# Performance work log

Measured on AMD Instinct MI355X. Metric: run time of the kernel, lower is better.

## Reference

```python
"""One layer of a chunk-causal hybrid streaming-encoder trunk (Griffin-style gated parallel merge).

Inputs:
  x : (BATCH, SEQ, D_MODEL) float32 residual stream
  p : (DEPTH, BATCH, SEQ, PLE_DIM) float32 per-layer input embeddings
  learned parameters stacked over DEPTH (see setup_inputs)
Output:
  (BATCH, SEQ, D_MODEL) float32

Per layer:
  u = RMSNorm(h); z = u @ W_in (single combined projection, columns partitioned into
  SWA q/k/v, FoX q/k/v, FoX forget-gate logits, two per-channel branch gates)
  branch A: sliding-window GQA (window 128 = 2 chunks, block-causal chunk mask) with ALiBi
            and learned per-head attention sinks, computed in banded 128-query blocks
  branch B: forgetting attention (FoX): logits + cumsum(log f) decay bias, per-frame causal,
            swept over 128-query blocks
  each branch projected to D_MODEL, merged by sigmoid gates, one output projection, residual add
  squared-ReLU MLP (pre-RMSNorm), residual add
  per-layer embedding: h += sigmoid(RMSNorm(h) @ W_g) * (p[i] @ W_p)
Final RMSNorm.
"""
import jax, jax.numpy as jnp
from jax import lax
import numpy as np

D_MODEL = 1024
BATCH = 2
SEQ = 8192
DEPTH = 1

CHUNK = 64
PLE_DIM = 256
HEAD_DIM = 64
SWA_HEADS = 8
SWA_KV_HEADS = 2
SWA_GROUP = SWA_HEADS // SWA_KV_HEADS
WINDOW = 128
SWA_BLOCK = WINDOW
FOX_HEADS = 8
FOX_BLOCK = 128
D_FF = 4 * D_MODEL
N_BRANCH = 2
RMS_EPS = 1e-6

SWA_Q = SWA_HEADS * HEAD_DIM
SWA_KV = SWA_KV_HEADS * HEAD_DIM
FOX_W = FOX_HEADS * HEAD_DIM
GATE_W = N_BRANCH * D_MODEL
SPLIT_POINTS = tuple(np.cumsum([SWA_Q, SWA_KV, SWA_KV, FOX_W, FOX_W, FOX_W, FOX_HEADS]).tolist())
D_IN = SPLIT_POINTS[-1] + GATE_W


def alibi_slopes(n_heads):
    return jnp.asarray(np.array([2.0 ** (-8.0 * (h + 1) / n_heads) for h in range(n_heads)], dtype=np.float32))


def rms_norm(x, g):
    x32 = x.astype(jnp.float32)
    y = x32 * lax.rsqrt(jnp.mean(jnp.square(x32), axis=-1, keepdims=True) + RMS_EPS)
    return (y * g.astype(jnp.float32)).astype(x.dtype)


def sliding_window_attention(q, k, v, sinks):
    """q: (B,S,SWA_HEADS,hd); k,v: (B,S,SWA_KV_HEADS,hd); sinks: (SWA_HEADS,). Returns (B,S,SWA_Q)."""
    B, S = q.shape[0], q.shape[1]
    nb = S // SWA_BLOCK
    SB = SWA_BLOCK
    qb = q.reshape(B, nb, SB, SWA_KV_HEADS, SWA_GROUP, HEAD_DIM)
    kb = k.reshape(B, nb, SB, SWA_KV_HEADS, HEAD_DIM)
    vb = v.reshape(B, nb, SB, SWA_KV_HEADS, HEAD_DIM)

    def band(t):
        prev = jnp.pad(t[:, :-1], ((0, 0), (1, 0), (0, 0), (0, 0), (0, 0)))
        return jnp.concatenate([prev, t], axis=2)

    k_band, v_band = band(kb), band(vb)
    s = jnp.einsum('bnqkgd,bnskd->bnkgqs', qb, k_band).astype(jnp.float32) * (HEAD_DIM ** -0.5)

    qi = jnp.arange(SB)[:, None] + SB
    si = jnp.arange(2 * SB)[None, :]
    chunk_diff = qi // CHUNK - si // CHUNK
    band_ok = (chunk_diff >= 0) & (chunk_diff <= WINDOW // CHUNK)
    real_key = (jnp.arange(nb)[:, None, None] > 0) | (si >= SB)[None]
    mask = band_ok[None] & real_key

    slopes = alibi_slopes(SWA_HEADS).reshape(SWA_KV_HEADS, SWA_GROUP)
    alibi = -slopes[:, :, None, None] * jnp.abs(qi - si).astype(jnp.float32)
    s = jnp.where(mask[None, :, None, None], s + alibi[None, None], -jnp.inf)

    sink = jnp.broadcast_to(sinks.astype(jnp.float32).reshape(SWA_KV_HEADS, SWA_GROUP)[None, None, :, :, None, None],
                            s.shape[:-1] + (1,))
    probs = jax.nn.softmax(jnp.concatenate([s, sink], axis=-1), axis=-1)[..., :-1]
    out = jnp.einsum('bnkgqs,bnskd->bnqkgd', probs.astype(v.dtype), v_band)
    return out.reshape(B, S, SWA_Q)


def forgetting_attention(q, k, v, f_logit):
    """FoX: q,k,v (B,S,FOX_HEADS,hd); f_logit (B,S,FOX_HEADS). Per-frame causal. Returns (B,S,FOX_W)."""
    B, S = q.shape[0], q.shape[1]
    nb = S // FOX_BLOCK
    log_f = jax.nn.log_sigmoid(f_logit.astype(jnp.float32))
    c = jnp.cumsum(log_f, axis=1)
    c_k = c.transpose(0, 2, 1)
    kh = k.transpose(0, 2, 1, 3)
    vh = v.transpose(0, 2, 1, 3)
    q_blocks = q.reshape(B, nb, FOX_BLOCK, FOX_HEADS, HEAD_DIM).transpose(1, 0, 3, 2, 4)
    c_blocks = c.reshape(B, nb, FOX_BLOCK, FOX_HEADS).transpose(1, 0, 3, 2)
    k_pos = jnp.arange(S)
    scale = HEAD_DIM ** -0.5

    def one_block(args):
        qb, cq, n = args
        s = jnp.einsum('bhqd,bhsd->bhqs', qb, kh).astype(jnp.float32) * scale
        s = s + cq[..., None] - c_k[:, :, None, :]
        q_pos = n * FOX_BLOCK + jnp.arange(FOX_BLOCK)
        s = jnp.where((k_pos[None, :] <= q_pos[:, None])[None, None], s, -jnp.inf)
        probs = jax.nn.softmax(s, axis=-1)
        return jnp.einsum('bhqs,bhsd->bhqd', probs.astype(vh.dtype), vh)

    out = lax.map(one_block, (q_blocks, c_blocks, jnp.arange(nb, dtype=jnp.int32)))
    return out.transpose(1, 0, 3, 2, 4).reshape(B, S, FOX_W)


def setup_inputs(seed: int = 0) -> dict:
    key = jax.random.key(seed)
    ks = jax.random.split(key, 18)

    def dense(k, fan_in, fan_out):
        return jax.random.normal(k, (DEPTH, fan_in, fan_out), jnp.float32) * fan_in ** -0.5

    def gain(k, shape):
        return 1.0 + 0.02 * jax.random.normal(k, shape, jnp.float32)

    return {
        "x": jax.random.normal(ks[0], (BATCH, SEQ, D_MODEL), jnp.float32),
        "p": jax.random.normal(ks[1], (DEPTH, BATCH, SEQ, PLE_DIM), jnp.float32),
        "g_mix": gain(ks[2], (DEPTH, D_MODEL)),
        "w_in": dense(ks[3], D_MODEL, D_IN),
        "b_forget": 3.0 + 0.5 * jax.random.normal(ks[4], (DEPTH, FOX_HEADS), jnp.float32),
        "swa_sinks": 0.5 * jax.random.normal(ks[5], (DEPTH, SWA_HEADS), jnp.float32),
        "w_br_swa": dense(ks[6], SWA_Q, D_MODEL),
        "w_br_fox": dense(ks[7], FOX_W, D_MODEL),
        "w_mix_out": dense(ks[8], D_MODEL, D_MODEL),
        "g_mlp": gain(ks[9], (DEPTH, D_MODEL)),
        "w_ff1": dense(ks[10], D_MODEL, D_FF),
        "w_ff2": dense(ks[11], D_FF, D_MODEL),
        "g_ple": gain(ks[12], (DEPTH, D_MODEL)),
        "w_ple_gate": dense(ks[13], D_MODEL, D_MODEL),
        "w_ple_proj": dense(ks[14], PLE_DIM, D_MODEL),
        "g_final": gain(ks[15], (D_MODEL,)),
    }


def reference(x, p, g_mix, w_in, b_forget, swa_sinks, w_br_swa, w_br_fox, w_mix_out,
              g_mlp, w_ff1, w_ff2, g_ple, w_ple_gate, w_ple_proj, g_final):
    B, S = x.shape[0], x.shape[1]
    h = x
    for i in range(DEPTH):
        u = rms_norm(h, g_mix[i])
        z = u @ w_in[i]
        q_a, k_a, v_a, q_b, k_b, v_b, f_b, gate_logits = jnp.split(z, SPLIT_POINTS, axis=-1)
        y_a = sliding_window_attention(
            q_a.reshape(B, S, SWA_HEADS, HEAD_DIM),
            k_a.reshape(B, S, SWA_KV_HEADS, HEAD_DIM),
            v_a.reshape(B, S, SWA_KV_HEADS, HEAD_DIM),
            swa_sinks[i]) @ w_br_swa[i]
        y_b = forgetting_attention(
            q_b.reshape(B, S, FOX_HEADS, HEAD_DIM),
            k_b.reshape(B, S, FOX_HEADS, HEAD_DIM),
            v_b.reshape(B, S, FOX_HEADS, HEAD_DIM),
            f_b + b_forget[i]) @ w_br_fox[i]
        gates = jax.nn.sigmoid(gate_logits).reshape(B, S, N_BRANCH, D_MODEL)
        mixed = gates[:, :, 0] * y_a + gates[:, :, 1] * y_b
        h = h + mixed @ w_mix_out[i]
        u = rms_norm(h, g_mlp[i])
        h = h + jnp.square(jax.nn.relu(u @ w_ff1[i])) @ w_ff2[i]
        ple_gate = jax.nn.sigmoid(rms_norm(h, g_ple[i]) @ w_ple_gate[i])
        h = h + ple_gate * (p[i] @ w_ple_proj[i])
    return rms_norm(h, g_final)
```

## Files before the change

### kernel.hip

```cpp
#include <hip/hip_runtime.h>
#include <hip/hip_cooperative_groups.h>
#include <cstdio>
#include <cstdint>
__device__ __forceinline__ int fresh_lane() { int l; asm volatile("v_mbcnt_lo_u32_b32 %0, -1, 0\n\tv_mbcnt_hi_u32_b32 %0, -1, %0" : "=v"(l)); return l; }

namespace pg8 {

#define PG8_LAS __attribute__((address_space(3)))
typedef unsigned short bf16_t;
typedef short bf16x8 __attribute__((ext_vector_type(8)));
typedef float f32x4 __attribute__((ext_vector_type(4)));
typedef unsigned u32x4 __attribute__((ext_vector_type(4)));
constexpr int BM = 256, BK = 64, HALF = 128, HTB = HALF * BK * 2  , STAGE_BYTES = 8 * HTB, NXCD = 8, WGM = 8;

__host__ __device__ __forceinline__ int lds_byte(int r, int c) { const int st = (r >> 4) * 2 + (c >> 5), rr = r & 15, cc = c & 31, ob = rr * 64 + cc * 2; return st * 1024 + (ob ^ (((ob >> 9) & 1) << 5)); }
__host__ __device__ __forceinline__ void stage_rc(int b, int& R, int& C) { const int st = b / 1024, sb = b % 1024, swz = sb ^ (((sb >> 9) & 1) << 5); R = (st >> 1) * 16 + swz / 64; C = (st & 1) * 32 + (swz % 64) / 2; }
__host__ __device__ __forceinline__ int perm32(int rho) { const int n = rho >> 4, i = rho & 15; return 8 * (i >> 2) + 4 * n + (i & 3); }

struct Unit { int pm, pn; };
struct Gemm { const bf16_t* A; const bf16_t* Bt; int M, N, K, lda; };

struct StaticOrder {
    int nM, nN, nwg, G, c;
    __host__ __device__ void init(int M, int N, int G_, int c_) { nM = M / BM; nN = N / BM; nwg = nM * nN; G = G_; c = c_; }
    __host__ __device__ bool next(int i, Unit& u) const {
        const long L = (long)i * G + c; if (L >= nwg) return false;
        int wgid = (int)L; { const int q = nwg / NXCD, r = nwg % NXCD, xcd = wgid % NXCD, off = wgid / NXCD; wgid = (xcd < r ? xcd * (q + 1) : r * (q + 1) + (xcd - r) * q) + off; }
        const int nig = WGM * nN, gid = wgid / nig, fm = gid * WGM, gsz = (nM - fm) < WGM ? (nM - fm) : WGM;
        u.pm = fm + ((wgid % nig) % gsz); u.pn = (wgid % nig) / gsz; return true;
    }
    __device__ __forceinline__ void a_ready(const Unit&) const {}
    __device__ __forceinline__ void done(const Unit&) const {}
};

__device__ __forceinline__ unsigned cvt_pk_bf16(float lo, float hi) { unsigned r; asm volatile("v_cvt_pk_bf16_f32 %0, %1, %2" : "=v"(r) : "v"(lo), "v"(hi)); return r; }
typedef float f32x2 __attribute__((ext_vector_type(2)));
constexpr int ZP = 4352;
constexpr float C2F = 0.125f * 1.4426950408889634f;
__device__ __forceinline__ float sigmoidf_fast(float x) { return __builtin_amdgcn_rcpf(1.0f + __builtin_amdgcn_exp2f(-1.4426950408889634f * x)); }
__device__ __forceinline__ f32x4 bf4_lo(unsigned a, unsigned b) { return (f32x4){__uint_as_float(a << 16), __uint_as_float(a & 0xffff0000u), __uint_as_float(b << 16), __uint_as_float(b & 0xffff0000u)}; }
__device__ __forceinline__ u32x4 pack8(f32x4 v0, f32x4 v1) { u32x4 w; w.x = cvt_pk_bf16(v0[0], v0[1]); w.y = cvt_pk_bf16(v0[2], v0[3]); w.z = cvt_pk_bf16(v1[0], v1[1]); w.w = cvt_pk_bf16(v1[2], v1[3]); return w; }
__device__ __forceinline__ float rstd_from_stats(const float* st, int row) { const f32x4* s = (const f32x4*)(st + (size_t)row * 16); const f32x4 a = s[0], b = s[1], c = s[2], d = s[3];
    const float t = ((a[0] + a[1]) + (a[2] + a[3])) + ((b[0] + b[1]) + (b[2] + b[3])) + ((c[0] + c[1]) + (c[2] + c[3])) + ((d[0] + d[1]) + (d[2] + d[3])); return 1.0f / sqrtf(t * (1.0f / 1024.0f) + 1e-6f); }
#define EPI_ROWS(...) _Pragma("unroll") for (int ai = 0; ai < 2; ++ai) _Pragma("unroll") for (int m = 0; m < 4; ++m) { const int row = u.pm * BM + ai * HALF + wr * 64 + m * 16 + fr; __VA_ARGS__ asm volatile("" ::: "memory"); }
#define EPI_COLS(...) _Pragma("unroll") for (int bj = 0; bj < 2; ++bj) { const int col = u.pn * BM + bj * HALF + wc * 32 + 8 * fq; const f32x4 a0 = acc[ai][bj][m][0], a1 = acc[ai][bj][m][1]; __VA_ARGS__ }
struct EpiZ { static constexpr bool PERM = true, AFTER_DRAIN = false; bf16_t* Z; unsigned* NM;
    __device__ __forceinline__ void operator()(const f32x4 (&acc)[2][2][4][2], const Unit& u, int wr, int wc, int fr, int fq) const {
        const int pn = u.pn; const int mode = (pn >= 9) ? 2 : ((pn == 0 || pn == 1 || pn == 3 || pn == 4) ? 1 : 0);
        const bool nrm = (pn >= 3 && pn <= 6); float mx0 = 0.f, mx1 = 0.f;
        EPI_ROWS( bf16_t* rowp = Z + (size_t)row * ZP; EPI_COLS( f32x4 v0 = a0, v1 = a1;
            if (mode == 1) { v0 = v0 * C2F; v1 = v1 * C2F; }
            else if (mode == 2) { _Pragma("unroll") for (int e = 0; e < 4; ++e) { v0[e] = sigmoidf_fast(v0[e]); v1[e] = sigmoidf_fast(v1[e]); } }
            if (nrm) { float ss = ((v0[0] * v0[0] + v0[1] * v0[1]) + (v0[2] * v0[2] + v0[3] * v0[3])) + ((v1[0] * v1[0] + v1[1] * v1[1]) + (v1[2] * v1[2] + v1[3] * v1[3]));
                ss += __shfl_xor(ss, 16); ss += __shfl_xor(ss, 32); if (bj == 0) mx0 = fmaxf(mx0, ss); else mx1 = fmaxf(mx1, ss); }
            *(u32x4*)(rowp + col) = pack8(v0, v1); ) )
        if (nrm) {
#pragma unroll
            for (int o = 1; o < 16; o <<= 1) { mx0 = fmaxf(mx0, __shfl_xor(mx0, o)); mx1 = fmaxf(mx1, __shfl_xor(mx1, o)); }
            if (fr == 0 && fq == 0) {
                const int isk = (pn >= 5), cr = (pn - (isk ? 5 : 3)) * 4 + (wc >> 1), half = wc & 1;
                unsigned* b0 = isk ? NM + 1024 + ((u.pm >> 5) * 8 + cr) * 2 + half : NM + (u.pm * 8 + cr) * 2 + half;
                atomicMax(b0, __float_as_uint(mx0 * 1.0001f)); atomicMax(b0 + 4, __float_as_uint(mx1 * 1.0001f));
            } }
    } };
#define EPI_GROUP(NR, ...) _Pragma("unroll") for (int ai = 0; ai < 2; ++ai) _Pragma("unroll") for (int mg = 0; mg < 4; mg += NR) { __VA_ARGS__ asm volatile("" ::: "memory"); }
#define EPI_ROWOF(mm) (u.pm * BM + ai * HALF + wr * 64 + (mm) * 16 + fr)
#define EPI_COLOF(bj) (u.pn * BM + (bj) * HALF + wc * 32 + 8 * fq)
struct EpiT1 { static constexpr bool PERM = true, AFTER_DRAIN = false; const bf16_t* G; bf16_t* T;
    __device__ __forceinline__ void operator()(const f32x4 (&acc)[2][2][4][2], const Unit& u, int wr, int wc, int fr, int fq) const {
        EPI_GROUP(4, u32x4 g[4][2];
            _Pragma("unroll") for (int i = 0; i < 4; ++i) _Pragma("unroll") for (int bj = 0; bj < 2; ++bj) g[i][bj] = *(const u32x4*)(G + (size_t)EPI_ROWOF(mg + i) * ZP + EPI_COLOF(bj));
            _Pragma("unroll") for (int i = 0; i < 4; ++i) _Pragma("unroll") for (int bj = 0; bj < 2; ++bj)
                *(u32x4*)(T + (size_t)EPI_ROWOF(mg + i) * 1024 + EPI_COLOF(bj)) = pack8(acc[ai][bj][mg + i][0] * bf4_lo(g[i][bj].x, g[i][bj].y), acc[ai][bj][mg + i][1] * bf4_lo(g[i][bj].z, g[i][bj].w)); )
    } };
struct EpiMix { static constexpr bool PERM = true, AFTER_DRAIN = false; const bf16_t* G; const bf16_t* T; bf16_t* O;
    __device__ __forceinline__ void operator()(const f32x4 (&acc)[2][2][4][2], const Unit& u, int wr, int wc, int fr, int fq) const {
        EPI_GROUP(4, u32x4 g[4][2]; u32x4 t[4][2];
            _Pragma("unroll") for (int i = 0; i < 4; ++i) _Pragma("unroll") for (int bj = 0; bj < 2; ++bj) { g[i][bj] = *(const u32x4*)(G + (size_t)EPI_ROWOF(mg + i) * ZP + EPI_COLOF(bj));
                t[i][bj] = *(const u32x4*)(T + (size_t)EPI_ROWOF(mg + i) * 1024 + EPI_COLOF(bj)); }
            _Pragma("unroll") for (int i = 0; i < 4; ++i) _Pragma("unroll") for (int bj = 0; bj < 2; ++bj) {
                const f32x4 v0 = bf4_lo(t[i][bj].x, t[i][bj].y) + acc[ai][bj][mg + i][0] * bf4_lo(g[i][bj].x, g[i][bj].y), v1 = bf4_lo(t[i][bj].z, t[i][bj].w) + acc[ai][bj][mg + i][1] * bf4_lo(g[i][bj].z, g[i][bj].w);
                *(u32x4*)(O + (size_t)EPI_ROWOF(mg + i) * 1024 + EPI_COLOF(bj)) = pack8(v0, v1); } )
    } };
struct EpiRes { static constexpr bool PERM = true, AFTER_DRAIN = false; const float* base; float* out; bf16_t* hb; float* st;
    __device__ __forceinline__ void operator()(const f32x4 (&acc)[2][2][4][2], const Unit& u, int wr, int wc, int fr, int fq) const {
        EPI_GROUP(4, f32x4 b[4][2][2];
            _Pragma("unroll") for (int i = 0; i < 4; ++i) _Pragma("unroll") for (int bj = 0; bj < 2; ++bj) { const float* bp = base + (size_t)EPI_ROWOF(mg + i) * 1024 + EPI_COLOF(bj); b[i][bj][0] = *(const f32x4*)bp; b[i][bj][1] = *(const f32x4*)(bp + 4); }
            _Pragma("unroll") for (int i = 0; i < 4; ++i) { float ss = 0.f; const int row = EPI_ROWOF(mg + i);
                _Pragma("unroll") for (int bj = 0; bj < 2; ++bj) { const size_t off = (size_t)row * 1024 + EPI_COLOF(bj); const f32x4 h0 = b[i][bj][0] + acc[ai][bj][mg + i][0], h1 = b[i][bj][1] + acc[ai][bj][mg + i][1];
                    *(f32x4*)(out + off) = h0; *(f32x4*)(out + off + 4) = h1; *(u32x4*)(hb + off) = pack8(h0, h1);
                    ss += ((h0[0] * h0[0] + h0[1] * h0[1]) + (h0[2] * h0[2] + h0[3] * h0[3])) + ((h1[0] * h1[0] + h1[1] * h1[1]) + (h1[2] * h1[2] + h1[3] * h1[3])); }
                ss += __shfl_xor(ss, 16); ss += __shfl_xor(ss, 32); if (fq == 0) st[(size_t)row * 16 + u.pn * 4 + wc] = ss; } )
    } };
struct EpiRelu2 { static constexpr bool PERM = true, AFTER_DRAIN = false; const float* st; bf16_t* O;
    __device__ __forceinline__ void operator()(const f32x4 (&acc)[2][2][4][2], const Unit& u, int wr, int wc, int fr, int fq) const {
        float rsv[2][4];
        _Pragma("unroll") for (int ai = 0; ai < 2; ++ai) { _Pragma("unroll") for (int m = 0; m < 4; ++m) rsv[ai][m] = rstd_from_stats(st, u.pm * BM + ai * HALF + wr * 64 + m * 16 + fr);
            asm volatile("" : "+v"(rsv[ai][0]), "+v"(rsv[ai][1]), "+v"(rsv[ai][2]), "+v"(rsv[ai][3]) :: "memory"); }
        EPI_ROWS( const float rs = rsv[ai][m]; EPI_COLS( f32x4 v0 = a0 * rs, v1 = a1 * rs;
            _Pragma("unroll") for (int e = 0; e < 4; ++e) { const float x0 = fmaxf(v0[e], 0.f), x1 = fmaxf(v1[e], 0.f); v0[e] = x0 * x0; v1[e] = x1 * x1; }
            *(u32x4*)(O + (size_t)row * 4096 + col) = pack8(v0, v1); ) )
    } };
struct EpiPP { static constexpr bool PERM = true, AFTER_DRAIN = false; bf16_t* T;
    __device__ __forceinline__ void operator()(const f32x4 (&acc)[2][2][4][2], const Unit& u, int wr, int wc, int fr, int fq) const {
        EPI_ROWS( EPI_COLS( *(u32x4*)(T + (size_t)row * 1024 + col) = pack8(a0, a1); ) )
    } };
struct EpiPle { static constexpr bool PERM = true, AFTER_DRAIN = false; const float* st_in; const bf16_t* T; float* h; float* st;
    __device__ __forceinline__ void operator()(const f32x4 (&acc)[2][2][4][2], const Unit& u, int wr, int wc, int fr, int fq) const {
        float rsv[2][4];
        _Pragma("unroll") for (int ai = 0; ai < 2; ++ai) { _Pragma("unroll") for (int m = 0; m < 4; ++m) rsv[ai][m] = rstd_from_stats(st_in, u.pm * BM + ai * HALF + wr * 64 + m * 16 + fr);
            asm volatile("" : "+v"(rsv[ai][0]), "+v"(rsv[ai][1]), "+v"(rsv[ai][2]), "+v"(rsv[ai][3]) :: "memory"); }
        EPI_GROUP(2, f32x4 hv[2][2][2]; u32x4 tv[2][2];
            _Pragma("unroll") for (int i = 0; i < 2; ++i) _Pragma("unroll") for (int bj = 0; bj < 2; ++bj) { const size_t off = (size_t)EPI_ROWOF(mg + i) * 1024 + EPI_COLOF(bj);
                    hv[i][bj][0] = *(const f32x4*)(h + off); hv[i][bj][1] = *(const f32x4*)(h + off + 4); tv[i][bj] = *(const u32x4*)(T + off); }
            _Pragma("unroll") for (int i = 0; i < 2; ++i) { float ss = 0.f; const int row = EPI_ROWOF(mg + i); const float rs = rsv[ai][mg + i];
                _Pragma("unroll") for (int bj = 0; bj < 2; ++bj) { const size_t off = (size_t)row * 1024 + EPI_COLOF(bj);
                    f32x4 g0 = acc[ai][bj][mg + i][0] * rs, g1 = acc[ai][bj][mg + i][1] * rs; _Pragma("unroll") for (int e = 0; e < 4; ++e) { g0[e] = sigmoidf_fast(g0[e]); g1[e] = sigmoidf_fast(g1[e]); }
                    const f32x4 h0 = hv[i][bj][0] + g0 * bf4_lo(tv[i][bj].x, tv[i][bj].y), h1 = hv[i][bj][1] + g1 * bf4_lo(tv[i][bj].z, tv[i][bj].w);
                    *(f32x4*)(h + off) = h0; *(f32x4*)(h + off + 4) = h1;
                    ss += ((h0[0] * h0[0] + h0[1] * h0[1]) + (h0[2] * h0[2] + h0[3] * h0[3])) + ((h1[0] * h1[0] + h1[1] * h1[1]) + (h1[2] * h1[2] + h1[3] * h1[3])); }
                ss += __shfl_xor(ss, 16); ss += __shfl_xor(ss, 32); if (fq == 0) st[(size_t)row * 16 + u.pn * 4 + wc] = ss; } )
    } };

template <class Epi, class Sched, bool ALIGN_EPI = false, bool SP2 = false>
__device__ __forceinline__ void gemm_phase(PG8_LAS unsigned char* lds, const Gemm g, const Sched& S, const Epi& E, const int wave_s) {
    const int tid = wave_s * 64 + fresh_lane(), wid = wave_s, lane = tid & 63, wr = wid >> 2, wc = wid & 3, fr = lane & 15, fq = lane >> 4;
    const int K = g.K, nt = K / BK;
    unsigned voffA[2], voffB[2];
#pragma unroll
    for (int i = 0; i < 2; ++i) { int R, C; stage_rc(tid * 16 + i * 8192, R, C); const int Rb = Epi::PERM ? ((R & ~31) + perm32(R & 31)) : R;
        voffA[i] = (unsigned)(R * g.lda + C) * 2u; voffB[i] = (unsigned)(Rb * K + C) * 2u; }
    const size_t kstep = (size_t)(BK * 2);
    const size_t hstepA = (size_t)HALF * g.lda * 2, hstepB = (size_t)HALF * K * 2;
    const size_t tstepA = 2 * hstepA, tstepB = 2 * hstepB;
    const unsigned ldsw = (unsigned)wid * 1024u;
    const int aoff = lds_byte(wr * 64 + fr, fq * 8), boff = lds_byte(wc * 32 + fr, fq * 8);
#define PG8_SA(b, h) (((b) * 2 + (h)) * HTB)
#define PG8_SB(b, h) ((4 + (b) * 2 + (h)) * HTB)
#define PG8_STAGE(bufoff, gbase, voff) do { _Pragma("unroll") for (int _i = 0; _i < 2; ++_i) \
        __builtin_amdgcn_global_load_lds((const unsigned*)((const char*)(gbase) + (voff)[_i]), (PG8_LAS unsigned*)(lds + (bufoff) + ldsw + _i * 8192), 16, 0, 0); } while (0)
#define PG8_LDA(dst, b, h) do { _Pragma("unroll") for (int m = 0; m < 4; ++m) _Pragma("unroll") for (int k = 0; k < 2; ++k) dst[m][k] = *(const PG8_LAS bf16x8*)(lds + PG8_SA(b, h) + aoff + m * 2048 + k * 1024); } while (0)
#define PG8_LDB(dst, b, h) do { _Pragma("unroll") for (int n = 0; n < 2; ++n) _Pragma("unroll") for (int k = 0; k < 2; ++k) dst[n][k] = *(const PG8_LAS bf16x8*)(lds + PG8_SB(b, h) + boff + n * 2048 + k * 1024); } while (0)
#define PG8_MMA(ai, bj, At, Bt) do { __builtin_amdgcn_s_setprio(1); _Pragma("unroll") for (int m = 0; m < 4; ++m) _Pragma("unroll") for (int n = 0; n < 2; ++n) _Pragma("unroll") for (int k = 0; k < 2; ++k) \
        acc[ai][bj][m][n] = __builtin_amdgcn_mfma_f32_16x16x32_bf16(Bt[n][k], At[m][k], acc[ai][bj][m][n], 0, 0, 0); __builtin_amdgcn_s_setprio(0); } while (0)
#define PG8_WAIT_V(n) asm volatile("s_waitcnt vmcnt(" #n ")" ::: "memory")
#define PG8_WAIT_L(n) asm volatile("s_waitcnt lgkmcnt(" #n ")" ::: "memory")
#define PG8_BAR __builtin_amdgcn_s_barrier()
#define PG8_SCHED __builtin_amdgcn_sched_barrier(0)
    Unit cur, nxt; int ui = 0;
    if (!S.next(0, cur)) return;
    f32x4 acc[2][2][4][2];
#pragma unroll
    for (int a = 0; a < 2; ++a)
#pragma unroll
        for (int b = 0; b < 2; ++b)
#pragma unroll
            for (int m = 0; m < 4; ++m)
#pragma unroll
                for (int n = 0; n < 2; ++n) acc[a][b][m][n] = (f32x4){0.f, 0.f, 0.f, 0.f};
    bf16x8 At[4][2], B0[2][2], B1[2][2];
    const char* cA = (const char*)g.A + (size_t)cur.pm * tstepA; const char* cB = (const char*)g.Bt + (size_t)cur.pn * tstepB;
    S.a_ready(cur);
    if constexpr (SP2) {
        PG8_STAGE(PG8_SB(0, 0), cB, voffB); PG8_STAGE(PG8_SB(0, 1), cB + hstepB, voffB); PG8_STAGE(PG8_SA(0, 0), cA, voffA); PG8_STAGE(PG8_SA(0, 1), cA + hstepA, voffA);
        if (wr == 1) PG8_BAR;
        PG8_WAIT_V(2); PG8_BAR;
        PG8_STAGE(PG8_SB(1, 0), cB + kstep, voffB); PG8_STAGE(PG8_SA(1, 0), cA + kstep, voffA); PG8_STAGE(PG8_SB(1, 1), cB + hstepB + kstep, voffB);
        PG8_WAIT_V(6); PG8_BAR;
    } else {
        PG8_STAGE(PG8_SB(0, 0), cB, voffB); PG8_STAGE(PG8_SA(0, 0), cA, voffA); PG8_STAGE(PG8_SB(0, 1), cB + hstepB, voffB); PG8_STAGE(PG8_SA(0, 1), cA + hstepA, voffA);
        if (wr == 1) PG8_BAR;
        PG8_WAIT_V(4); PG8_BAR;
        PG8_STAGE(PG8_SB(1, 0), cB + kstep, voffB); PG8_STAGE(PG8_SA(1, 0), cA + kstep, voffA); PG8_STAGE(PG8_SB(1, 1), cB + hstepB + kstep, voffB);
        PG8_WAIT_V(6); PG8_BAR;
    }
    for (;;) {
        const bool has_next = S.next(ui + 1, nxt);
        const char* nA = has_next ? (const char*)g.A + (size_t)nxt.pm * tstepA : cA; const char* nB = has_next ? (const char*)g.Bt + (size_t)nxt.pn * tstepB : cB;
        for (int t = 0; t < nt; t += 2) {
            const bool last = (t == nt - 2);
            const char* a1 = cA + (size_t)(t + 1) * kstep;
            const char* a2 = last ? nA : cA + (size_t)(t + 2) * kstep; const char* b2 = last ? nB : cB + (size_t)(t + 2) * kstep;
            const char* a3 = a2 + kstep; const char* b3 = b2 + kstep;
            if (last && has_next) S.a_ready(nxt);
            if constexpr (SP2) {
            PG8_LDB(B0, 0, 0); PG8_LDB(B1, 0, 1); PG8_SCHED; PG8_LDA(At, 0, 0); PG8_STAGE(PG8_SA(1, 1), a1 + hstepA, voffA);
            PG8_WAIT_V(8); PG8_WAIT_L(0); PG8_BAR; PG8_MMA(0, 0, At, B0); PG8_MMA(0, 1, At, B1); PG8_BAR; PG8_SCHED;
            PG8_LDA(At, 0, 1); PG8_STAGE(PG8_SB(0, 0), b2, voffB); PG8_STAGE(PG8_SB(0, 1), b2 + hstepB, voffB); PG8_STAGE(PG8_SA(0, 0), a2, voffA);
            PG8_WAIT_V(8); PG8_WAIT_L(0); PG8_BAR; PG8_MMA(1, 0, At, B0); PG8_MMA(1, 1, At, B1); PG8_BAR; PG8_SCHED;
            PG8_LDB(B0, 1, 0); PG8_LDB(B1, 1, 1); PG8_SCHED; PG8_LDA(At, 1, 0); PG8_STAGE(PG8_SA(0, 1), a2 + hstepA, voffA);
            PG8_WAIT_V(8); PG8_WAIT_L(0); PG8_BAR; PG8_MMA(0, 0, At, B0); PG8_MMA(0, 1, At, B1); PG8_BAR; PG8_SCHED;
            PG8_LDA(At, 1, 1); PG8_STAGE(PG8_SB(1, 0), b3, voffB); PG8_STAGE(PG8_SB(1, 1), b3 + hstepB, voffB); PG8_STAGE(PG8_SA(1, 0), a3, voffA);
            PG8_WAIT_V(8); PG8_WAIT_L(0); PG8_BAR; PG8_MMA(1, 0, At, B0); PG8_MMA(1, 1, At, B1); PG8_BAR; PG8_SCHED;
            } else {
            PG8_LDB(B0, 0, 0); PG8_SCHED; PG8_LDA(At, 0, 0); PG8_STAGE(PG8_SA(1, 1), a1 + hstepA, voffA);
            PG8_WAIT_L(8); PG8_BAR; PG8_WAIT_L(0); PG8_MMA(0, 0, At, B0); PG8_BAR; PG8_SCHED;
            PG8_LDB(B1, 0, 1); PG8_STAGE(PG8_SB(0, 0), b2, voffB);
            PG8_BAR; PG8_WAIT_L(0); PG8_MMA(0, 1, At, B1); PG8_BAR;
            PG8_LDA(At, 0, 1); PG8_STAGE(PG8_SA(0, 0), a2, voffA);
            PG8_BAR; PG8_WAIT_L(0); PG8_MMA(1, 0, At, B0); PG8_BAR; PG8_SCHED;
            PG8_STAGE(PG8_SB(0, 1), b2 + hstepB, voffB);
            PG8_WAIT_V(6); PG8_BAR; PG8_MMA(1, 1, At, B1); PG8_BAR;
            PG8_LDB(B0, 1, 0); PG8_SCHED; PG8_LDA(At, 1, 0); PG8_STAGE(PG8_SA(0, 1), a2 + hstepA, voffA);
            PG8_WAIT_L(8); PG8_BAR; PG8_WAIT_L(0); PG8_MMA(0, 0, At, B0); PG8_BAR; PG8_SCHED;
            PG8_LDB(B1, 1, 1); PG8_STAGE(PG8_SB(1, 0), b3, voffB);
            PG8_BAR; PG8_WAIT_L(0); PG8_MMA(0, 1, At, B1); PG8_BAR;
            PG8_LDA(At, 1, 1); PG8_STAGE(PG8_SA(1, 0), a3, voffA);
            PG8_BAR; PG8_WAIT_L(0); PG8_MMA(1, 0, At, B0); PG8_BAR; PG8_SCHED;
            PG8_STAGE(PG8_SB(1, 1), b3 + hstepB, voffB);
            PG8_WAIT_V(6); PG8_BAR; PG8_MMA(1, 1, At, B1); PG8_BAR;
            }
        }
        if constexpr (ALIGN_EPI) { if (wr == 0) PG8_BAR; }
        if constexpr (!Epi::AFTER_DRAIN) { E(acc, cur, wr, wc, fr, fq); S.done(cur); }
        if (!has_next) break;
#pragma unroll
        for (int a = 0; a < 2; ++a)
#pragma unroll
            for (int b = 0; b < 2; ++b)
#pragma unroll
                for (int m = 0; m < 4; ++m)
#pragma unroll
                    for (int n = 0; n < 2; ++n) acc[a][b][m][n] = (f32x4){0.f, 0.f, 0.f, 0.f};
        cur = nxt; cA = nA; cB = nB; ++ui;
        if constexpr (ALIGN_EPI) { if (wr == 1) PG8_BAR; }
    }
    PG8_WAIT_V(0);
    if constexpr (!ALIGN_EPI) { if (wr == 0) PG8_BAR; }
    PG8_BAR;
    if constexpr (Epi::AFTER_DRAIN) { E.fused(acc, cur, wr, wc, fr, fq, lds, wid, lane); S.done(cur); }
#undef PG8_SA
#undef PG8_SB
#undef PG8_STAGE
#undef PG8_LDA
#undef PG8_LDB
#undef PG8_MMA
#undef PG8_WAIT_V
#undef PG8_WAIT_L
#undef PG8_BAR
#undef PG8_SCHED
}
}
#ifndef PG8_SP2
#define PG8_SP2 true
#endif
#ifndef PG8_ALIGN
#define PG8_ALIGN true
#endif
#include <hip/hip_bf16.h>
#include <cmath>
namespace attn_body {
using bf16=__hip_bfloat16;
using bf16x8=__attribute__((ext_vector_type(8)))short;
using s16x4=__attribute__((ext_vector_type(4)))short;
using f32x16=__attribute__((ext_vector_type(16)))float;
using u32x4=__attribute__((ext_vector_type(4)))unsigned;
constexpr int BATCH=2,SEQ=8192,D=64,DM=4352;
constexpr int NW=8,QBLK=32,QB=QBLK*NW,KVBLK=64,NQB=SEQ/QB;
constexpr int ATTN_PITCH=DM, ATTN_UNIT_ROWS=QB;
__device__ __forceinline__ int crow(int r,int hi){return (r&3)+8*(r>>2)+4*hi;}
#define SBAR() __builtin_amdgcn_sched_barrier(0)
__device__ __forceinline__ void cmask(f32x16&p0,f32x16&p1,int jb,int qrel,int hi){
  const float NEG=-INFINITY; int kb=64*jb+4*hi;
  #pragma unroll
  for(int r=0;r<16;++r){int kv=kb+(r&3)+8*(r>>2); if(kv>qrel)p0[r]=NEG; if(kv+32>qrel)p1[r]=NEG;}
}

constexpr int NSLOT=3, SLOTB=8192; typedef float f32x4v __attribute__((ext_vector_type(4))); constexpr int LDS_BIAS=86016;
constexpr int LDS_K=0, LDS_V=NSLOT*SLOTB, LDS_WS=2*NSLOT*SLOTB, LDS_OST=LDS_WS+NW*64*4, LDS_BYTES=LDS_OST+NW*4096;
constexpr float C2=0.125f*1.4426950408889634f;
__device__ __forceinline__ void glds16(const void*gsrc,unsigned lds_dst){unsigned keep;
  asm volatile("s_mov_b32 %0, m0\n\ts_mov_b32 m0, %2\n\ts_nop 0\n\tglobal_load_lds_dwordx4 %1, off\n\ts_mov_b32 m0, %0":"=&s"(keep):"v"(gsrc),"s"(lds_dst):"memory");}
__device__ __forceinline__ float max3f(float a,float b,float c){float r;asm("v_max3_f32 %0, %1, %2, %3":"=v"(r):"v"(a),"v"(b),"v"(c));return r;}
__device__ __forceinline__ float max2f(float a,float b){float r;asm("v_max_f32_e32 %0, %1, %2":"=v"(r):"v"(a),"v"(b));return r;}
// ... 358 lines not shown
            asm volatile("s_waitcnt vmcnt(0)" ::: "memory");
            const unsigned og = xb_add(&bar[XB_TOP], 1u);
            const unsigned tg = og / nx;
            if (og + 1u == (tg + 1u) * nx) xb_add(&bar[XB_TOPGEN], 1u);
            else XB_SPIN(xb_ld(&bar[XB_TOPGEN]) == tg, bar);
            __builtin_amdgcn_fence(__ATOMIC_ACQUIRE, "agent");
            xb_add(&bar[XB_XGEN(b.x)], 1u);
            asm volatile("s_waitcnt vmcnt(0)" ::: "memory");
        } else {
            XB_SPIN(xb_ld(&bar[XB_XGEN(b.x)]) == gen, bar);
            __builtin_amdgcn_fence(__ATOMIC_ACQUIRE, "agent");
            asm volatile("s_waitcnt vmcnt(0)" ::: "memory");
        }
    }
    __syncthreads();
}
struct Frame {
    LAS unsigned char* lds; int wave, vcu, G;
};
__device__ __forceinline__ void p0_transpose_item(const float* W, int ldw, int K, int N, int split, int extra, const float* gs, bf16* WT, LAS float* scr, int item, int lane) {
    const int nblk = N / 32, kb = item / nblk, nb = item % nblk, k0 = 64 * kb, n0 = 32 * nb, s0 = n0 + (n0 >= split ? extra : 0);
    const float* src = W + (size_t)(k0 + (lane >> 5)) * ldw + s0 + (lane & 31);
    float w[32];
#pragma unroll
    for (int i = 0; i < 32; ++i) w[i] = src[(size_t)(2 * i) * ldw];
    const int c = lane & 7;
    f32x4 g0 = (f32x4){1.f, 1.f, 1.f, 1.f}, g1 = g0;
    if (gs) { g0 = *(const f32x4*)(gs + k0 + 8 * c); g1 = *(const f32x4*)(gs + k0 + 8 * c + 4); }
#pragma unroll
    for (int i = 0; i < 32; ++i) scr[(2 * i + (lane >> 5)) * 33 + (lane & 31)] = w[i];
    LDS_WAIT(); asm volatile("" ::: "memory");
#pragma unroll
    for (int j = 0; j < 4; ++j) { const int n = (lane >> 3) + 8 * j; const LAS float* s = scr + (8 * c) * 33 + n;
        v4u o; o.x = pk2(s[0 * 33] * g0.x, s[1 * 33] * g0.y); o.y = pk2(s[2 * 33] * g0.z, s[3 * 33] * g0.w); o.z = pk2(s[4 * 33] * g1.x, s[5 * 33] * g1.y); o.w = pk2(s[6 * 33] * g1.z, s[7 * 33] * g1.w);
        *(GAS v4u*)(WT + (size_t)(n0 + n) * K + k0 + 8 * c) = o; }
    LDS_WAIT(); asm volatile("" ::: "memory");
}
struct Args { const float* in[16]; float* out; unsigned char* ws; };
constexpr int WF_OFF = 8 * 8704;

__global__ void __launch_bounds__(NWAVES * 64, 2) mk_fwd(Args args) {
    extern __shared__ __attribute__((aligned(16))) unsigned char lds[];
    cg::grid_group grid = cg::this_grid();
    Frame F;
    F.lds = (LAS unsigned char*)lds;
    F.wave = __builtin_amdgcn_readfirstlane((int)threadIdx.x >> 6);
    F.G = gridDim.x; { const int bx = blockIdx.x; F.vcu = (F.G % 8 == 0) ? (bx % 8) * (F.G / 8) + bx / 8 : bx; }
    unsigned char* ws = args.ws;
    const float* x = args.in[0]; const float* p_in = args.in[1]; const float* g_mix = args.in[2]; const float* w_in = args.in[3]; const float* b_forget = args.in[4];
    const float* sinks = args.in[5]; const float* w_br_swa = args.in[6]; const float* w_br_fox = args.in[7]; const float* w_mix = args.in[8]; const float* g_mlp = args.in[9];
    const float* w_ff1 = args.in[10]; const float* w_ff2 = args.in[11]; const float* g_ple = args.in[12]; const float* w_pg = args.in[13]; const float* w_pp = args.in[14]; const float* g_final = args.in[15];
    float* out = args.out;
    bf16 *WIN_t = (bf16*)(ws + WS_WIN), *WA_t = (bf16*)(ws + WS_WA), *WB_t = (bf16*)(ws + WS_WB), *WMIX_t = (bf16*)(ws + WS_WMIX), *W1_t = (bf16*)(ws + WS_W1), *W2_t = (bf16*)(ws + WS_W2), *WG_t = (bf16*)(ws + WS_WG), *WP_t = (bf16*)(ws + WS_WP);
    float *LF = (float*)(ws + WS_LF), *CB = (float*)(ws + WS_CB), *ST1 = (float*)(ws + WS_ST1), *ST2 = (float*)(ws + WS_ST2), *ST3 = (float*)(ws + WS_ST3);
    bf16 *PB = (bf16*)(ws + WS_PB), *XN = (bf16*)(ws + WS_XN), *HN = (bf16*)(ws + WS_HN), *Z = (bf16*)(ws + WS_Z), *HB = (bf16*)(ws + WS_Z); bf16* PP = (bf16*)(ws + WS_Z);
    unsigned* NM = (unsigned*)(ws + WS_NM);
    const int gw = F.vcu * NWAVES + F.wave, NGW = F.G * NWAVES;

    for (int u = threadIdx.x; u < 128; u += NWAVES * 64) ((LAS unsigned*)(F.lds + RING_BYTES))[u] = 0u;
    __syncthreads();
    XcdBarrier bar = xcd_barrier_post((unsigned*)(ws + WS_CTL), (volatile LAS unsigned*)(F.lds + MISC_OFF) + 8);
#define GRID_BAR() do { const int l_ = fresh_lane(); xcd_barrier(bar, (F.wave == 0) && (l_ == 0)); } while (0)
    {
        const int p0_tid = threadIdx.x, p0_lane = p0_tid & 63;
        for (int i = blockIdx.x * (NWAVES * 64) + p0_tid; i < 1024 + 32; i += F.G * NWAVES * 64) NM[i] = 0u;
        LAS float* wfT = (LAS float*)(F.lds + WF_OFF);
        for (int i = p0_tid; i < 8 * D; i += NWAVES * 64) { const int k = i >> 3, h = i & 7; wfT[h * 1024 + k] = g_mix[k] * w_in[(size_t)k * DIN_SRC + 2304 + h]; }
        __syncthreads();
        f32x4 gm4[4];
#pragma unroll
        for (int j = 0; j < 4; ++j) gm4[j] = ((const GAS f32x4*)g_mix)[64 * j + p0_lane];
        const float bfg = b_forget[p0_lane & 7];
        f32x4 v[4];
        if (gw < M) { const GAS f32x4* xr = (const GAS f32x4*)(x + (size_t)gw * D) + p0_lane;
#pragma unroll
            for (int j = 0; j < 4; ++j) v[j] = xr[64 * j]; }
        for (int m = gw; m < M; m += NGW) {
            f32x4 vn[4]; const int mn = (m + NGW < M) ? m + NGW : m;
            { const GAS f32x4* xr = (const GAS f32x4*)(x + (size_t)mn * D) + p0_lane;
#pragma unroll
              for (int j = 0; j < 4; ++j) vn[j] = xr[64 * j]; }
            float ss = 0.f;
#pragma unroll
            for (int j = 0; j < 4; ++j) ss += (v[j].x * v[j].x + v[j].y * v[j].y) + (v[j].z * v[j].z + v[j].w * v[j].w);
            float a8[8];
#pragma unroll
            for (int h = 0; h < 8; ++h) { float a = 0.f;
#pragma unroll
                for (int j = 0; j < 4; ++j) { const f32x4 w = ((const LAS f32x4*)wfT)[h * 256 + 64 * j + p0_lane]; a += (v[j].x * w.x + v[j].y * w.y) + (v[j].z * w.z + v[j].w * w.w); }
                a8[h] = a; }
#pragma unroll
            for (int o = 1; o < 64; o <<= 1) { ss += __shfl_xor(ss, o);
#pragma unroll
                for (int h = 0; h < 8; ++h) a8[h] += __shfl_xor(a8[h], o); }
            const float rstd = 1.f / sqrtf(ss * (1.f / D) + RMS_EPS);
            float fsel = a8[0];
#pragma unroll
            for (int h = 1; h < 8; ++h) fsel = (p0_lane == h) ? a8[h] : fsel;
            if (p0_lane < 8) { const float xf = fsel * rstd + bfg; const float ls = fminf(xf, 0.f) - log1pf(expf(-fabsf(xf)));
                LF[(size_t)((m >> 13) * 8 + p0_lane) * T + (m & (T - 1))] = ls; }
            GAS unsigned long long* o8 = (GAS unsigned long long*)(XN + (size_t)m * D) + p0_lane;
#pragma unroll
            for (int j = 0; j < 4; ++j) { const f32x4 y = v[j] * rstd * gm4[j];
                o8[64 * j] = (unsigned long long)pk2(y.x, y.y) | ((unsigned long long)pk2(y.z, y.w) << 32); }
#pragma unroll
            for (int j = 0; j < 4; ++j) v[j] = vn[j];
        }
        for (int i = gw * 64 + p0_lane; i < M * PLE / 32; i += NGW * 64) { f32x4 a[8];
#pragma unroll
            for (int q = 0; q < 4; ++q) { a[2 * q] = ((const GAS f32x4*)p_in)[2 * (i + q * (M * PLE / 32))]; a[2 * q + 1] = ((const GAS f32x4*)p_in)[2 * (i + q * (M * PLE / 32)) + 1]; }
#pragma unroll
            for (int q = 0; q < 4; ++q) { v4u o; o.x = pk2(a[2 * q].x, a[2 * q].y); o.y = pk2(a[2 * q].z, a[2 * q].w); o.z = pk2(a[2 * q + 1].x, a[2 * q + 1].y); o.w = pk2(a[2 * q + 1].z, a[2 * q + 1].w); ((GAS v4u*)PB)[i + q * (M * PLE / 32)] = o; } }
        LAS float* scr = (LAS float*)(F.lds + F.wave * 8704);
        constexpr int I_IN = (D / 64) * (NZ / 32), I_A = (512 / 64) * (D / 32), I_MIX = (D / 64) * (D / 32), I_1 = (D / 64) * (FF / 32), I_2 = (FF / 64) * (D / 32), I_P = (PLE / 64) * (D / 32);
        constexpr int NITEMS = I_IN + 2 * I_A + I_MIX + I_1 + I_2 + I_MIX + I_P;
        for (int it = gw; it < NITEMS; it += NGW) {
            int r = it;
            if (r < I_IN) { p0_transpose_item(w_in, DIN_SRC, D, NZ, 2304, 8, nullptr, WIN_t, scr, r, p0_lane); continue; } r -= I_IN;
            if (r < I_A) { p0_transpose_item(w_br_swa, D, 512, D, 1 << 30, 0, nullptr, WA_t, scr, r, p0_lane); continue; } r -= I_A;
            if (r < I_A) { p0_transpose_item(w_br_fox, D, 512, D, 1 << 30, 0, nullptr, WB_t, scr, r, p0_lane); continue; } r -= I_A;
            if (r < I_MIX) { p0_transpose_item(w_mix, D, D, D, 1 << 30, 0, nullptr, WMIX_t, scr, r, p0_lane); continue; } r -= I_MIX;
            if (r < I_1) { p0_transpose_item(w_ff1, FF, D, FF, 1 << 30, 0, g_mlp, W1_t, scr, r, p0_lane); continue; } r -= I_1;
            if (r < I_2) { p0_transpose_item(w_ff2, D, FF, D, 1 << 30, 0, nullptr, W2_t, scr, r, p0_lane); continue; } r -= I_2;
            if (r < I_MIX) { p0_transpose_item(w_pg, D, D, D, 1 << 30, 0, g_ple, WG_t, scr, r, p0_lane); continue; } r -= I_MIX;
            p0_transpose_item(w_pp, D, PLE, D, 1 << 30, 0, nullptr, WP_t, scr, r, p0_lane);
        }
    }
    grid.sync();

    for (int bh = blockIdx.x; bh < 16; bh += gridDim.x) {
        const int c_lane = fresh_lane(), c_tid = F.wave * 64 + c_lane;
        const GAS f32x4* src = (const GAS f32x4*)(LF + (size_t)bh * T) + c_tid * 4;
        f32x4 v[4]; float run = 0.f;
#pragma unroll
        for (int j = 0; j < 4; ++j) { v[j] = src[j];
#pragma unroll
            for (int e = 0; e < 4; ++e) { run += v[j][e]; v[j][e] = run; } }
        float sc = run;
#pragma unroll
        for (int o = 1; o < 64; o <<= 1) { const float n = __shfl_up(sc, o); if (c_lane >= o) sc += n; }
        LAS float* wt = (LAS float*)F.lds;
        if (c_lane == 63) wt[F.wave] = sc;
        __syncthreads();
        float woff = 0.f;
        for (int w = 0; w < F.wave; ++w) woff += wt[w];
        const float off = woff + sc - run;
        GAS f32x4* dst = (GAS f32x4*)(CB + (size_t)bh * T) + c_tid * 4;
#pragma unroll
        for (int j = 0; j < 4; ++j) dst[j] = (v[j] + off) * (-LOG2E);
        __syncthreads();
    }
    {
        pg8::Gemm g{XN, WIN_t, M, NZ, D, D}; pg8::StaticOrder S; S.init(M, NZ, F.G, (int)blockIdx.x);
        pg8::EpiZ E{Z, NM};
        pg8::gemm_phase<pg8::EpiZ, pg8::StaticOrder, PG8_ALIGN, PG8_SP2>(F.lds, g, S, E, F.wave);
    }
    GRID_BAR();

    for (int id = F.vcu; id < 256; id += F.G) {
        const int bh = id >> 4, s = id & 15, b = bh >> 3, h = bh & 7;
        const attn_body::bf16* Zb = (const attn_body::bf16*)Z + (size_t)b * T * NZ;
        const attn_body::bf16* Qh = Zb + 768 + h * 64; const attn_body::bf16* Kh = Zb + 1280 + h * 64; const attn_body::bf16* Vh = Zb + 1792 + h * 64;
        const float* cb = CB + (size_t)bh * T;
        const float km = sqrtf(__uint_as_float(NM[1024 + bh * 2]) + __uint_as_float(NM[1024 + bh * 2 + 1]));
        const int pmA = b * 32 + (31 - s), pmB = b * 32 + s;
        const float qkA = 2.04f * km * sqrtf(__uint_as_float(NM[(pmA * 8 + h) * 2]) + __uint_as_float(NM[(pmA * 8 + h) * 2 + 1]));
        const float qkB = 2.04f * km * sqrtf(__uint_as_float(NM[(pmB * 8 + h) * 2]) + __uint_as_float(NM[(pmB * 8 + h) * 2 + 1]));
        attn_body::attn_unit<24>(F.wave, 31 - s, Qh, Kh, Vh, (attn_body::bf16*)Qh, cb, qkA, (char*)lds);
        attn_body::attn_unit<24>(F.wave, s, Qh, Kh, Vh, (attn_body::bf16*)Qh, cb, qkB, (char*)lds);
    }
    for (int id = F.vcu; id < 512; id += F.G) {
        const int bh = id >> 5, qb = id & 31, b = bh >> 3, h = bh & 7;
        const attn_body::bf16* Zb = (const attn_body::bf16*)Z + (size_t)b * T * NZ;
        const attn_body::bf16* Qh = Zb + h * 64; const attn_body::bf16* Kh = Zb + 512 + (h >> 2) * 64; const attn_body::bf16* Vh = Zb + 640 + (h >> 2) * 64;
        const float slope2 = exp2f(-(float)(h + 1)) * LOG2E, sink2 = sinks[h] * LOG2E;
        attn_body::swa_unit(F.wave, qb, Qh, Kh, Vh, (attn_body::bf16*)Qh, slope2, sink2, (char*)lds);
    }
    GRID_BAR();

    {
        pg8::StaticOrder S; S.init(M, D, F.G, (int)blockIdx.x);
        { pg8::Gemm g{Z, WA_t, M, D, 512, NZ}; pg8::EpiT1 E{Z + 2304, (bf16*)out}; pg8::gemm_phase<pg8::EpiT1, pg8::StaticOrder, PG8_ALIGN, PG8_SP2>(F.lds, g, S, E, F.wave); }
        { pg8::Gemm g{Z + 768, WB_t, M, D, 512, NZ}; pg8::EpiMix E{Z + 3328, (const bf16*)out, XN}; pg8::gemm_phase<pg8::EpiMix, pg8::StaticOrder, PG8_ALIGN, PG8_SP2>(F.lds, g, S, E, F.wave); }
    }
    GRID_BAR();

    {
        pg8::Gemm g{XN, WMIX_t, M, D, D, D}; pg8::StaticOrder S; S.init(M, D, F.G, (int)blockIdx.x);
        pg8::EpiRes E{x, out, HN, ST1};
        pg8::gemm_phase<pg8::EpiRes, pg8::StaticOrder, PG8_ALIGN, PG8_SP2>(F.lds, g, S, E, F.wave);
    }
    GRID_BAR();

    {
        pg8::Gemm g{HN, W1_t, M, FF, D, D}; pg8::StaticOrder S; S.init(M, FF, F.G, (int)blockIdx.x);
        pg8::EpiRelu2 E{ST1, HB};
        pg8::gemm_phase<pg8::EpiRelu2, pg8::StaticOrder, PG8_ALIGN, PG8_SP2>(F.lds, g, S, E, F.wave);
    }
    GRID_BAR();

    {
        pg8::Gemm g{HB, W2_t, M, D, FF, FF}; pg8::StaticOrder S; S.init(M, D, F.G, (int)blockIdx.x);
        pg8::EpiRes E{out, out, XN, ST2};
        pg8::gemm_phase<pg8::EpiRes, pg8::StaticOrder, PG8_ALIGN, PG8_SP2>(F.lds, g, S, E, F.wave);
    }
    GRID_BAR();

    {
        pg8::StaticOrder S; S.init(M, D, F.G, (int)blockIdx.x);
        { pg8::Gemm g{PB, WP_t, M, D, PLE, PLE}; pg8::EpiPP E{PP}; pg8::gemm_phase<pg8::EpiPP, pg8::StaticOrder, PG8_ALIGN, PG8_SP2>(F.lds, g, S, E, F.wave); }
        { pg8::Gemm g{XN, WG_t, M, D, D, D}; pg8::EpiPle E{ST2, PP, out, ST3}; pg8::gemm_phase<pg8::EpiPle, pg8::StaticOrder, PG8_ALIGN, PG8_SP2>(F.lds, g, S, E, F.wave); }
    }
    GRID_BAR();

    const int f_lane = fresh_lane();
    for (int m = gw; m < M; m += NGW) {
        float t = (f_lane < 16) ? ST3[(size_t)m * 16 + f_lane] : 0.f;
        const float rstd = 1.f / sqrtf(wave_sum(t) * (1.f / D) + RMS_EPS);
        GAS f32x4* xr = (GAS f32x4*)(out + (size_t)m * D) + f_lane;
#pragma unroll
        for (int j = 0; j < 4; ++j) { const f32x4 gm = ((const GAS f32x4*)g_final)[64 * j + f_lane]; xr[64 * j] = xr[64 * j] * rstd * gm; }
    }
}

extern "C" void kernel_launch(void* const* d_in, const int* in_sizes, int n_in, void* d_out, int out_size, void* d_ws, size_t ws_size, hipStream_t stream) {
    static int grid = 0;
    if (grid == 0) {
        if (n_in != 16 || in_sizes[0] != M * D || out_size != M * D || ws_size < WS_END) { fprintf(stderr, "kernel_launch: unexpected shapes (n_in %d, in0 %d, out %d, ws %zu); nothing launched\n", n_in, n_in > 0 ? in_sizes[0] : -1, out_size, ws_size); grid = -1; return; }
        int dev = 0, cus = 0, per_cu = 0;
        if (hipGetDevice(&dev) != hipSuccess || hipDeviceGetAttribute(&cus, hipDeviceAttributeMultiprocessorCount, dev) != hipSuccess) { grid = -1; return; }
        if (hipFuncSetAttribute((const void*)mk_fwd, hipFuncAttributeMaxDynamicSharedMemorySize, LDS_BYTES) != hipSuccess) { fprintf(stderr, "kernel_launch: hipFuncSetAttribute failed\n"); grid = -1; return; }
        if (hipOccupancyMaxActiveBlocksPerMultiprocessor(&per_cu, (const void*)mk_fwd, NWAVES * 64, LDS_BYTES) != hipSuccess || per_cu < 1) { fprintf(stderr, "kernel_launch: occupancy query failed (%d)\n", per_cu); (void)hipGetLastError(); per_cu = 1; }
        if (per_cu > 1) per_cu = 1;
        grid = cus * per_cu;
    }
    if (grid < 0) return;
    if (hipMemsetAsync((char*)d_ws + WS_CTL, 0, CTL_ZERO_BYTES, stream) != hipSuccess) { fprintf(stderr, "kernel_launch: memset failed\n"); return; }
    Args a{};
    for (int i = 0; i < 16; ++i) a.in[i] = (const float*)d_in[i];
    a.out = (float*)d_out; a.ws = (unsigned char*)d_ws;
    void* kargs[] = {&a};
    hipError_t e = hipLaunchCooperativeKernel((const void*)mk_fwd, dim3(grid), dim3(NWAVES * 64), kargs, LDS_BYTES, stream);
    if (e != hipSuccess) fprintf(stderr, "kernel_launch: cooperative launch failed: %s (grid %d)\n", hipGetErrorString(e), grid);
}
```

Before: 844.6 us.

## Replace static attention work split with atomic-counter dynamic queue ordered longest-first

The FoX and SWA attention phases now pull work items from a global atomic counter instead of a static strided assignment. FoX blocks are issued first, longest (latest query block) first, followed by the SWA blocks, to balance load across CUs. It also adds unused helpers (OneUnit, EpiNone, a pn_off field on EpiZ) and reserves 64 empty queue slots, apparently scaffolding for later overlap with the GEMM. Each item costs an atomic plus two block barriers, and the counter must be reset between launches or the phase does no work.

```diff
diff --git a/kernel.hip b/kernel.hip
--- a/kernel.hip
+++ b/kernel.hip
@@ -35,6 +35,7 @@
 
 __device__ __forceinline__ unsigned cvt_pk_bf16(float lo, float hi) { unsigned r; asm volatile("v_cvt_pk_bf16_f32 %0, %1, %2" : "=v"(r) : "v"(lo), "v"(hi)); return r; }
 typedef float f32x2 __attribute__((ext_vector_type(2)));
+struct OneUnit { int pm, pn; __device__ bool next(int i, Unit& u) const { if (i) return false; u.pm = pm; u.pn = pn; return true; } __device__ __forceinline__ void a_ready(const Unit&) const {} __device__ __forceinline__ void done(const Unit&) const {} };
 constexpr int ZP = 4352;
 constexpr float C2F = 0.125f * 1.4426950408889634f;
 __device__ __forceinline__ float sigmoidf_fast(float x) { return __builtin_amdgcn_rcpf(1.0f + __builtin_amdgcn_exp2f(-1.4426950408889634f * x)); }
@@ -44,16 +45,16 @@
     const float t = ((a[0] + a[1]) + (a[2] + a[3])) + ((b[0] + b[1]) + (b[2] + b[3])) + ((c[0] + c[1]) + (c[2] + c[3])) + ((d[0] + d[1]) + (d[2] + d[3])); return 1.0f / sqrtf(t * (1.0f / 1024.0f) + 1e-6f); }
 #define EPI_ROWS(...) _Pragma("unroll") for (int ai = 0; ai < 2; ++ai) _Pragma("unroll") for (int m = 0; m < 4; ++m) { const int row = u.pm * BM + ai * HALF + wr * 64 + m * 16 + fr; __VA_ARGS__ asm volatile("" ::: "memory"); }
 #define EPI_COLS(...) _Pragma("unroll") for (int bj = 0; bj < 2; ++bj) { const int col = u.pn * BM + bj * HALF + wc * 32 + 8 * fq; const f32x4 a0 = acc[ai][bj][m][0], a1 = acc[ai][bj][m][1]; __VA_ARGS__ }
-struct EpiZ { static constexpr bool PERM = true, AFTER_DRAIN = false; bf16_t* Z; unsigned* NM;
+struct EpiZ { static constexpr bool PERM = true, AFTER_DRAIN = false; bf16_t* Z; unsigned* NM; int pn_off;
     __device__ __forceinline__ void operator()(const f32x4 (&acc)[2][2][4][2], const Unit& u, int wr, int wc, int fr, int fq) const {
-        const int pn = u.pn; const int mode = (pn >= 9) ? 2 : ((pn == 0 || pn == 1 || pn == 3 || pn == 4) ? 1 : 0);
+        const int pn = u.pn + pn_off; const int mode = (pn >= 9) ? 2 : ((pn == 0 || pn == 1 || pn == 3 || pn == 4) ? 1 : 0);
         const bool nrm = (pn >= 3 && pn <= 6); float mx0 = 0.f, mx1 = 0.f;
         EPI_ROWS( bf16_t* rowp = Z + (size_t)row * ZP; EPI_COLS( f32x4 v0 = a0, v1 = a1;
             if (mode == 1) { v0 = v0 * C2F; v1 = v1 * C2F; }
             else if (mode == 2) { _Pragma("unroll") for (int e = 0; e < 4; ++e) { v0[e] = sigmoidf_fast(v0[e]); v1[e] = sigmoidf_fast(v1[e]); } }
             if (nrm) { float ss = ((v0[0] * v0[0] + v0[1] * v0[1]) + (v0[2] * v0[2] + v0[3] * v0[3])) + ((v1[0] * v1[0] + v1[1] * v1[1]) + (v1[2] * v1[2] + v1[3] * v1[3]));
                 ss += __shfl_xor(ss, 16); ss += __shfl_xor(ss, 32); if (bj == 0) mx0 = fmaxf(mx0, ss); else mx1 = fmaxf(mx1, ss); }
-            *(u32x4*)(rowp + col) = pack8(v0, v1); ) )
+            *(u32x4*)(rowp + col + pn_off * BM) = pack8(v0, v1); ) )
         if (nrm) {
 #pragma unroll
             for (int o = 1; o < 16; o <<= 1) { mx0 = fmaxf(mx0, __shfl_xor(mx0, o)); mx1 = fmaxf(mx1, __shfl_xor(mx1, o)); }
@@ -120,6 +121,11 @@
                     *(f32x4*)(h + off) = h0; *(f32x4*)(h + off + 4) = h1;
                     ss += ((h0[0] * h0[0] + h0[1] * h0[1]) + (h0[2] * h0[2] + h0[3] * h0[3])) + ((h1[0] * h1[0] + h1[1] * h1[1]) + (h1[2] * h1[2] + h1[3] * h1[3])); }
                 ss += __shfl_xor(ss, 16); ss += __shfl_xor(ss, 32); if (fq == 0) st[(size_t)row * 16 + u.pn * 4 + wc] = ss; } )
+    } };
+
+struct EpiNone { static constexpr bool PERM = true, AFTER_DRAIN = false; float* sink;
+    __device__ __forceinline__ void operator()(const f32x4 (&acc)[2][2][4][2], const Unit& u, int wr, int wc, int fr, int fq) const {
+        if (acc[0][0][0][0][0] == 1.2345e33f) sink[0] = 1.f;
     } };
 
 template <class Epi, class Sched, bool ALIGN_EPI = false, bool SP2 = false>
@@ -784,29 +790,39 @@
     }
     {
         pg8::Gemm g{XN, WIN_t, M, NZ, D, D}; pg8::StaticOrder S; S.init(M, NZ, F.G, (int)blockIdx.x);
-        pg8::EpiZ E{Z, NM};
+        pg8::EpiZ E{Z, NM, 0};
         pg8::gemm_phase<pg8::EpiZ, pg8::StaticOrder, PG8_ALIGN, PG8_SP2>(F.lds, g, S, E, F.wave);
     }
     GRID_BAR();
 
-    for (int id = F.vcu; id < 256; id += F.G) {
-        const int bh = id >> 4, s = id & 15, b = bh >> 3, h = bh & 7;
-        const attn_body::bf16* Zb = (const attn_body::bf16*)Z + (size_t)b * T * NZ;
-        const attn_body::bf16* Qh = Zb + 768 + h * 64; const attn_body::bf16* Kh = Zb + 1280 + h * 64; const attn_body::bf16* Vh = Zb + 1792 + h * 64;
-        const float* cb = CB + (size_t)bh * T;
-        const float km = sqrtf(__uint_as_float(NM[1024 + bh * 2]) + __uint_as_float(NM[1024 + bh * 2 + 1]));
-        const int pmA = b * 32 + (31 - s), pmB = b * 32 + s;
-        const float qkA = 2.04f * km * sqrtf(__uint_as_float(NM[(pmA * 8 + h) * 2]) + __uint_as_float(NM[(pmA * 8 + h) * 2 + 1]));
-        const float qkB = 2.04f * km * sqrtf(__uint_as_float(NM[(pmB * 8 + h) * 2]) + __uint_as_float(NM[(pmB * 8 + h) * 2 + 1]));
-        attn_body::attn_unit<24>(F.wave, 31 - s, Qh, Kh, Vh, (attn_body::bf16*)Qh, cb, qkA, (char*)lds);
-        attn_body::attn_unit<24>(F.wave, s, Qh, Kh, Vh, (attn_body::bf16*)Qh, cb, qkB, (char*)lds);
-    }
-    for (int id = F.vcu; id < 512; id += F.G) {
-        const int bh = id >> 5, qb = id & 31, b = bh >> 3, h = bh & 7;
-        const attn_body::bf16* Zb = (const attn_body::bf16*)Z + (size_t)b * T * NZ;
-        const attn_body::bf16* Qh = Zb + h * 64; const attn_body::bf16* Kh = Zb + 512 + (h >> 2) * 64; const attn_body::bf16* Vh = Zb + 640 + (h >> 2) * 64;
-        const float slope2 = exp2f(-(float)(h + 1)) * LOG2E, sink2 = sinks[h] * LOG2E;
-        attn_body::swa_unit(F.wave, qb, Qh, Kh, Vh, (attn_body::bf16*)Qh, slope2, sink2, (char*)lds);
+    {
+        unsigned* qctr = (unsigned*)(ws + WS_CTL) + 3584;
+        volatile LAS unsigned* qslot = (volatile LAS unsigned*)(F.lds + RING_BYTES + 16);
+        for (;;) {
+            { const int l_ = fresh_lane(); if (F.wave == 0 && l_ == 0) qslot[0] = __hip_atomic_fetch_add(qctr, 1u, __ATOMIC_RELAXED, __HIP_MEMORY_SCOPE_AGENT); }
+            __syncthreads();
+            const int idx = __builtin_amdgcn_readfirstlane((int)qslot[0]);
+            __syncthreads();
+            if (idx >= 64 + 512 + 512) break;
+            if (idx < 64) {
+                continue;
+            } else if (idx < 64 + 512) {
+                const int j = idx - 64, qb = 31 - (j >> 4), bh = j & 15, b = bh >> 3, h = bh & 7;
+                const attn_body::bf16* Zb = (const attn_body::bf16*)Z + (size_t)b * T * NZ;
+                const attn_body::bf16* Qh = Zb + 768 + h * 64; const attn_body::bf16* Kh = Zb + 1280 + h * 64; const attn_body::bf16* Vh = Zb + 1792 + h * 64;
+                const float* cb = CB + (size_t)bh * T;
+                const float km = sqrtf(__uint_as_float(NM[1024 + bh * 2]) + __uint_as_float(NM[1024 + bh * 2 + 1]));
+                const int pmA = b * 32 + qb;
+                const float qkA = 2.04f * km * sqrtf(__uint_as_float(NM[(pmA * 8 + h) * 2]) + __uint_as_float(NM[(pmA * 8 + h) * 2 + 1]));
+                attn_body::attn_unit<24>(F.wave, qb, Qh, Kh, Vh, (attn_body::bf16*)Qh, cb, qkA, (char*)lds);
+            } else {
+                const int j = idx - 64 - 512, bh = j >> 5, qb = j & 31, b = bh >> 3, h = bh & 7;
+                const attn_body::bf16* Zb = (const attn_body::bf16*)Z + (size_t)b * T * NZ;
+                const attn_body::bf16* Qh = Zb + h * 64; const attn_body::bf16* Kh = Zb + 512 + (h >> 2) * 64; const attn_body::bf16* Vh = Zb + 640 + (h >> 2) * 64;
+                const float slope2 = exp2f(-(float)(h + 1)) * LOG2E, sink2 = sinks[h] * LOG2E;
+                attn_body::swa_unit(F.wave, qb, Qh, Kh, Vh, (attn_body::bf16*)Qh, slope2, sink2, (char*)lds);
+            }
+        }
     }
     GRID_BAR();
 
```

Result: faster. 818.1 us (-3.1%).
